# Optimization experiments

Hardware: AMD Instinct MI355X
Metric: run time of the kernel (lower is better)

Reference implementation:

```python
import jax, jax.numpy as jnp
from jax import lax

D_MODEL = 1024
BATCH = 4
SEQ = 4096
DEPTH = 2

HEAD_DIM = 64
MOBA_HEADS = 4
MOBA_BLOCK = 256
MOBA_TOPK = 3
MOBA_QCHUNK = 128
LRU_WIDTH = 256
LRU_BLOCKS = 4
LRU_BLOCK_DIM = LRU_WIDTH // LRU_BLOCKS
CONV_WIDTH = 4
LRU_C = 8.0
DIL_HEADS = 4
DIL_CONFIGS = ((128, 1), (512, 4), (2048, 16))
DIL_QBLOCK = 128
GLA_HEADS = 4
GLA_DK = 32
GLA_DV = 64
GLA_LOWRANK = 16
GLA_TAU = 16.0
GLA_CHUNK = 32

ROPE_THETA = 10000.0
LN_EPS = 1e-5
NEG = -1e30
MOD_SCALE = 0.1

A_W = MOBA_HEADS * HEAD_DIM
B_W = LRU_WIDTH
C_W = DIL_HEADS * HEAD_DIM
D_KW = GLA_HEADS * GLA_DK
D_W = GLA_HEADS * GLA_DV
D_MIX = A_W + B_W + C_W + D_W
COLS = (('a_q', A_W), ('a_k', A_W), ('a_v', A_W), ('a_g', A_W),
        ('b_x', B_W), ('b_g', B_W),
        ('c_q', C_W), ('c_k', C_W), ('c_v', C_W), ('c_g', C_W),
        ('d_q', D_KW), ('d_k', D_KW), ('d_v', D_W), ('d_g', D_W), ('d_r', GLA_LOWRANK))
D_IN = sum(w for _, w in COLS)
DEEPNORM_ALPHA = (2 * DEPTH) ** 0.25
DEEPNORM_BETA = (8 * DEPTH) ** -0.25


F32 = jnp.float32


def _layer_norm(x, g=None, b=None):
    xf = x.astype(F32)
    mu = jnp.mean(xf, -1, keepdims=True)
    var = jnp.mean(jnp.square(xf - mu), -1, keepdims=True)
    y = (xf - mu) * lax.rsqrt(var + LN_EPS)
    if g is not None:
        y = y * g + b
    return y.astype(x.dtype)


def _softmax_lse(s):
    m = jnp.max(s, -1, keepdims=True)
    e = jnp.exp(s - m)
    zsum = jnp.sum(e, -1, keepdims=True)
    return e / zsum, (m + jnp.log(zsum))[..., 0]


def _heads(z, n, dh):
    B, S, _ = z.shape
    return z.reshape(B, S, n, dh)


def _to_bhsd(t):
    return t.transpose(0, 2, 1, 3)


def _rope(x, pos):
    half = x.shape[-1] // 2
    inv = ROPE_THETA ** (-jnp.arange(half, dtype=F32) / half)
    ang = pos.astype(F32)[..., None] * inv
    cos = jnp.cos(ang)[:, :, None, :]
    sin = jnp.sin(ang)[:, :, None, :]
    xf = x.astype(F32)
    x1, x2 = xf[..., :half], xf[..., half:]
    return jnp.concatenate([x1 * cos - x2 * sin, x1 * sin + x2 * cos], -1).astype(x.dtype)


def _moba(q, k, v):
    B, H, S, hd = q.shape
    nb = -(-S // MOBA_BLOCK)
    sp = nb * MOBA_BLOCK
    padw = ((0, 0), (0, 0), (0, sp - S), (0, 0))
    qp = jnp.pad(q, padw).astype(F32) * hd ** -0.5
    kp = jnp.pad(k, padw).astype(F32)
    vp = jnp.pad(v, padw).astype(F32)
    qb = qp.reshape(B, H, nb, MOBA_BLOCK, hd)
    kb = kp.reshape(B, H, nb, MOBA_BLOCK, hd)
    vb = vp.reshape(B, H, nb, MOBA_BLOCK, hd)
    causal = jnp.tril(jnp.ones((MOBA_BLOCK, MOBA_BLOCK), bool))
    s_own = jnp.where(causal, jnp.einsum('bhnqd,bhnkd->bhnqk', qb, kb), NEG)
    p_own, lse_own = _softmax_lse(s_own)
    o_own = jnp.einsum('bhnqk,bhnkd->bhnqd', p_own, vb).reshape(B, H, sp, hd)
    lse_own = lse_own.reshape(B, H, sp)
    topk = min(MOBA_TOPK, nb - 1)
    if topk == 0:
        return o_own[:, :, :S].astype(q.dtype)
    qblk = jnp.arange(sp) // MOBA_BLOCK
    k_mean = jnp.mean(kb, axis=3)
    gate = jnp.einsum('bhsd,bhnd->bhsn', qp, k_mean)
    gate = jnp.where(jnp.arange(nb)[None, :] < qblk[:, None], gate, NEG)
    _, sel = lax.top_k(gate, topk)
    valid = sel < qblk[:, None]
    nc = sp // MOBA_QCHUNK

    def to_chunks(t):
        return jnp.moveaxis(t.reshape(B, H, nc, MOBA_QCHUNK, t.shape[-1]), 2, 0)

    bi = jnp.arange(B)[:, None, None, None]
    hi = jnp.arange(H)[None, :, None, None]

    def chunk(args):
        qc, selc, validc = args
        kg = kb[bi, hi, selc]
        vg = vb[bi, hi, selc]
        s = jnp.einsum('bhqd,bhqnkd->bhqnk', qc, kg)
        s = jnp.where(validc[..., None], s, NEG).reshape(B, H, MOBA_QCHUNK, topk * MOBA_BLOCK)
        p, lse = _softmax_lse(s)
        o = jnp.einsum('bhqnk,bhqnkd->bhqd', p.reshape(B, H, MOBA_QCHUNK, topk, MOBA_BLOCK), vg)
        return o, lse

    o_sel, lse_sel = lax.map(chunk, (to_chunks(qp), to_chunks(sel), to_chunks(valid)))
    o_sel = jnp.moveaxis(o_sel, 0, 2).reshape(B, H, sp, hd)
    lse_sel = jnp.moveaxis(lse_sel, 0, 2).reshape(B, H, sp)
    m = jnp.maximum(lse_own, lse_sel)
    w_own = jnp.exp(lse_own - m)
    w_sel = jnp.exp(lse_sel - m)
    o = (w_own[..., None] * o_own + w_sel[..., None] * o_sel) / (w_own + w_sel)[..., None]
    return o[:, :, :S].astype(q.dtype)


def _dilated_branch(q, k, v, window, dil):
    B, H, S, hd = q.shape
    n_steps = window // dil
    QB = DIL_QBLOCK
    L = -(-S // (dil * QB)) * QB
    sp = L * dil
    nb = L // QB

    def regroup(t):
        t = jnp.pad(t, ((0, 0), (0, 0), (0, sp - S), (0, 0)))
        return t.reshape(B, H, L, dil, hd).transpose(0, 1, 3, 2, 4).reshape(B, H, dil, nb, QB, hd)

    def prev_block(t):
        return jnp.pad(t[:, :, :, :-1], ((0, 0), (0, 0), (0, 0), (1, 0), (0, 0), (0, 0)))

    qb, kb, vb = regroup(q), regroup(k), regroup(v)
    kk = jnp.concatenate([prev_block(kb), kb], axis=4)
    vv = jnp.concatenate([prev_block(vb), vb], axis=4)
    qi = jnp.arange(QB)[:, None]
    kj = jnp.arange(2 * QB)[None, :]
    dist = qi + QB - kj
    band = (dist >= 0) & (dist <= n_steps)
    first = (jnp.arange(nb) == 0)[:, None, None] & (kj < QB)[None]
    valid = band[None] & ~first
    s = jnp.where(valid, jnp.einsum('bhrnqd,bhrnkd->bhrnqk', qb, kk), NEG)
    p, lse = _softmax_lse(s)
    o = jnp.einsum('bhrnqk,bhrnkd->bhrnqd', p, vv)
    o = o.reshape(B, H, dil, L, hd).transpose(0, 1, 3, 2, 4).reshape(B, H, sp, hd)[:, :, :S]
    lse = lse.reshape(B, H, dil, L).transpose(0, 1, 3, 2).reshape(B, H, sp)[:, :, :S]
    return o, lse


def _dilated(q, k, v):
    hd = q.shape[-1]
    qf = q.astype(F32) * hd ** -0.5
    kf = k.astype(F32)
    vf = v.astype(F32)
    outs, lses = [], []
    for window, dil in DIL_CONFIGS:
        o, l = _dilated_branch(qf, kf, vf, window, dil)
        outs.append(o)
        lses.append(l)
    wts = jax.nn.softmax(jnp.stack(lses, 0), axis=0)
    o = jnp.einsum('cbhs,cbhsd->bhsd', wts, jnp.stack(outs, 0))
    return o.astype(q.dtype)


def _causal_conv(x, w, b):
    C = x.shape[-1]
    y = lax.conv_general_dilated(x, w[:, None, :], window_strides=(1,),
                                 padding=[(CONV_WIDTH - 1, 0)],
                                 dimension_numbers=('NWC', 'WIO', 'NWC'),
                                 feature_group_count=C)
    return y + b


def _rg_lru(x, w_a, b_a, w_x, b_x, lam):
    B, S, W = x.shape
    xb = x.reshape(B, S, LRU_BLOCKS, LRU_BLOCK_DIM)
    r = jax.nn.sigmoid(jnp.einsum('bsgi,gio->bsgo', xb, w_a).reshape(B, S, W) + b_a).astype(F32)
    i = jax.nn.sigmoid(jnp.einsum('bsgi,gio->bsgo', xb, w_x).reshape(B, S, W) + b_x).astype(F32)
    log_a = -LRU_C * r * jax.nn.softplus(-lam.astype(F32))
    a = jnp.exp(log_a)
    u = jnp.sqrt(-jnp.expm1(2.0 * log_a)) * (i * x.astype(F32))

    def combine(left, right):
        a1, b1 = left
        a2, b2 = right
        return a1 * a2, a2 * b1 + b2

    _, h = lax.associative_scan(combine, (a, u), axis=1)
    return h.astype(x.dtype)


def _gla(q, k, v, log_alpha):
    B, H, S, dk = q.shape
    dv = v.shape[-1]
    C = GLA_CHUNK
    nc = S // C

    def rs(t):
        return t.astype(F32).reshape(B, H, nc, C, t.shape[-1])

    qc = rs(q) * dk ** -0.5
    kc, vc, gc = rs(k), rs(v), rs(log_alpha)
    bcum = jnp.cumsum(gc, axis=3)
    causal = jnp.tril(jnp.ones((C, C), bool))
    diff = bcum[..., :, None, :] - bcum[..., None, :, :]
    decay = jnp.exp(jnp.where(causal[..., None], diff, NEG))
    A = jnp.einsum('bhnid,bhnjd,bhnijd->bhnij', qc, kc, decay)
    o_intra = jnp.einsum('bhnij,bhnjv->bhniv', A, vc)
    q_in = qc * jnp.exp(bcum)
    b_last = bcum[..., -1:, :]
    kv = jnp.einsum('bhnjd,bhnjv->bhndv', kc * jnp.exp(b_last - bcum), vc)
    chunk_decay = jnp.exp(b_last[..., 0, :])

    def step(state, inp):
        qi, kvi, dec = inp
        o = jnp.einsum('bhid,bhdv->bhiv', qi, state)
        return dec[..., None] * state + kvi, o

    xs = (jnp.moveaxis(q_in, 2, 0), jnp.moveaxis(kv, 2, 0), jnp.moveaxis(chunk_decay, 2, 0))
    _, o_inter = lax.scan(step, jnp.zeros((B, H, dk, dv), F32), xs)
    o = o_intra + jnp.moveaxis(o_inter, 0, 2)
    return o.reshape(B, H, S, dv)


def _layer(x, c, pos, w_mod, b_mod, w_in, conv_w, conv_b, lru_wa, lru_ba, lru_wx, lru_bx,
           lru_lam, gla_wr, gla_br, gla_gn, w_out, ln_g, ln_b):
    B, S, _ = x.shape
    shift, scale, gate = jnp.split(c @ w_mod + b_mod, 3, axis=-1)
    u = _layer_norm(x) * (1 + scale[:, None]) + shift[:, None]
    z = u @ w_in
    p = {}
    off = 0
    for name, w in COLS:
        p[name] = z[..., off:off + w]
        off += w
    qa = _rope(_heads(p['a_q'], MOBA_HEADS, HEAD_DIM), pos)
    ka = _rope(_heads(p['a_k'], MOBA_HEADS, HEAD_DIM), pos)
    va = _heads(p['a_v'], MOBA_HEADS, HEAD_DIM)
    ya = _moba(_to_bhsd(qa), _to_bhsd(ka), _to_bhsd(va)).transpose(0, 2, 1, 3).reshape(B, S, A_W)
    yb = _rg_lru(_causal_conv(p['b_x'], conv_w, conv_b), lru_wa, lru_ba, lru_wx, lru_bx, lru_lam)
    qc = _rope(_heads(p['c_q'], DIL_HEADS, HEAD_DIM), pos)
    kc = _rope(_heads(p['c_k'], DIL_HEADS, HEAD_DIM), pos)
    vc = _heads(p['c_v'], DIL_HEADS, HEAD_DIM)
    yc = _dilated(_to_bhsd(qc), _to_bhsd(kc), _to_bhsd(vc)).transpose(0, 2, 1, 3).reshape(B, S, C_W)
    log_alpha = jax.nn.log_sigmoid((p['d_r'] @ gla_wr + gla_br).astype(F32)) / GLA_TAU
    yd = _gla(_to_bhsd(_heads(p['d_q'], GLA_HEADS, GLA_DK)),
              _to_bhsd(_heads(p['d_k'], GLA_HEADS, GLA_DK)),
              _to_bhsd(_heads(p['d_v'], GLA_HEADS, GLA_DV)),
              _to_bhsd(_heads(log_alpha, GLA_HEADS, GLA_DK)))
    yd = yd * lax.rsqrt(jnp.mean(yd * yd, -1, keepdims=True) + LN_EPS) * gla_gn.astype(F32)
# ... rest of the reference not shown
```

## Files before the change

kernel.hip:

```cpp
#include <hip/hip_runtime.h>
#include <hip/hip_cooperative_groups.h>
#include <cstdio>
#include <cstdint>
namespace cg = cooperative_groups;

typedef unsigned short bf16_t;
typedef short bf16x8 __attribute__((ext_vector_type(8)));
typedef short bf16x4 __attribute__((ext_vector_type(4)));
typedef float f32x4 __attribute__((ext_vector_type(4)));
typedef unsigned u32x4 __attribute__((ext_vector_type(4)));
typedef unsigned u32x2 __attribute__((ext_vector_type(2)));

constexpr int D = 1024, NB = 4, S = 4096, T = NB * S, DEPTH = 2;
constexpr int DIN = 3344, ZP = 3344, NPAD = 3456;
constexpr int C_AQ = 0, C_AK = 256, C_AV = 512, C_AG = 768, C_BX = 1024, C_BG = 1280, C_CQ = 1536, C_CK = 1792,
              C_CV = 2048, C_CG = 2304, C_DQ = 2560, C_DK = 2688, C_DV = 2816, C_DG = 3072, C_DR = 3328;
constexpr float DN_ALPHA = 1.4142135623730951f;
constexpr int LDP = 72;
constexpr int SMEM_BYTES = 65536;
constexpr int BIG = 1000000;

constexpr size_t WS_CTL = 0;
constexpr size_t WS_CNT = 16384;
constexpr size_t WS_WINT = 32768;
constexpr size_t WS_WOUTT = WS_WINT + (size_t)DEPTH * NPAD * 1024 * 2;
constexpr size_t WS_MOD = WS_WOUTT + (size_t)DEPTH * 1024 * 1024 * 2;
constexpr size_t WS_COS = WS_MOD + (size_t)DEPTH * NB * 3072 * 4;
constexpr size_t WS_SIN = WS_COS + (size_t)T * 32 * 4;
constexpr size_t WS_U = WS_SIN + (size_t)T * 32 * 4;
constexpr size_t WS_Z = WS_U + (size_t)T * 1024 * 2;
constexpr size_t WS_KPART = WS_Z + (size_t)T * ZP * 2;
constexpr size_t WS_DILO = WS_KPART + (size_t)256 * 256 * 4;
constexpr size_t WS_DILL = WS_DILO + (size_t)3 * T * 256 * 2;
constexpr size_t WS_GKV = WS_DILL + (size_t)3 * T * 4 * 4;
constexpr size_t WS_GDEC = WS_GKV + (size_t)2048 * 2048 * 4;
constexpr size_t WS_LH = WS_GDEC + (size_t)2048 * 32 * 4;
constexpr size_t WS_LP = WS_LH + (size_t)T * 256 * 4;
constexpr size_t WS_LC = WS_LP + (size_t)T * 256 * 4;
constexpr size_t WS_LWT = WS_LC + (size_t)NB * 128 * 256 * 4;
constexpr size_t WS_END = WS_LWT + (size_t)DEPTH * 2 * 4 * 64 * 64 * 2;

struct Params {
    const float *x, *c; const int* pos;
    const float *w_mod, *b_mod, *w_in, *conv_w, *conv_b, *lru_wa, *lru_ba, *lru_wx, *lru_bx, *lru_lam, *gla_wr, *gla_br, *gla_gn, *w_out, *ln_g, *ln_b;
    float* out; unsigned char* ws;
};

__device__ __forceinline__ float bf2f(bf16_t h) { return __uint_as_float(((unsigned)h) << 16); }
typedef __bf16 hbf16x2 __attribute__((ext_vector_type(2)));
typedef float f32x2 __attribute__((ext_vector_type(2)));
__device__ __forceinline__ unsigned pack2(float a, float b) { f32x2 v = {a, b}; hbf16x2 r = __builtin_convertvector(v, hbf16x2); return __builtin_bit_cast(unsigned, r); }
__device__ __forceinline__ bf16_t f2bf(float f) { return (bf16_t)(pack2(f, 0.f) & 0xffffu); }
__device__ __forceinline__ float silu_f(float x) { return x / (1.f + __expf(-x)); }
__device__ __forceinline__ float sigmoid_f(float x) { return 1.f / (1.f + __expf(-x)); }
__device__ __forceinline__ int tid_opq() { int t = threadIdx.x; asm volatile("" : "+v"(t)); return t; }
__device__ __forceinline__ float wsum(float v) {
#pragma unroll
    for (int o = 32; o; o >>= 1) v += __shfl_xor(v, o);
    return v;
}

#define XB_TMO      128
#define XB_XCNT(j)  (256  + 64 * (j))
#define XB_XSUB(j)  (1280 + 64 * (j))
#define XB_XGEN(j)  (2304 + 64 * (j))
#define XB_TOP      3328
#define XB_TOPGEN   3392
#define XCD_BAR_WORDS 3456
#define XB_SPIN_CAP (1u << 18)
#define LAS __attribute__((address_space(3)))
__device__ __forceinline__ unsigned xb_ld(unsigned* p)              { return __hip_atomic_load(p, __ATOMIC_RELAXED, __HIP_MEMORY_SCOPE_AGENT); }
__device__ __forceinline__ unsigned xb_add(unsigned* p, unsigned v) { return __hip_atomic_fetch_add(p, v, __ATOMIC_RELAXED, __HIP_MEMORY_SCOPE_AGENT); }
__device__ __forceinline__ unsigned xb_xcc_id() { return (unsigned)__builtin_amdgcn_s_getreg((3 << 11) | 20) & 0xFu; }
#define XB_SPIN(cond, bar) do { unsigned _sp = 0; while (cond) { __builtin_amdgcn_s_sleep(1); \
    if ((++_sp & 255u) == 0u) { if (xb_ld(&(bar)[XB_TMO])) break; if (_sp > XB_SPIN_CAP) { atomicAdd(&(bar)[XB_TMO], 1u); break; } } } } while (0)
struct XcdBarrier { unsigned* bar; unsigned x; volatile LAS unsigned* st; };
__device__ __forceinline__ XcdBarrier xcd_barrier_post(unsigned* bar, volatile LAS unsigned* st) {
    XcdBarrier b; b.bar = bar; b.x = xb_xcc_id(); b.st = st;
    if (threadIdx.x == 0) (void)xb_add(&bar[XB_XCNT(b.x)], 1u);
    return b;
}
__device__ __forceinline__ void xcd_barrier_complete(unsigned* bar, unsigned x, unsigned& nloc, unsigned& nx) {
    const unsigned G = gridDim.x * gridDim.y * gridDim.z;
    unsigned sum, cnt, mine, sp = 0u;
    for (;;) {
        sum = 0u; cnt = 0u; mine = 0u;
#pragma unroll
        for (unsigned j = 0; j < 16; ++j) { const unsigned c = xb_ld(&bar[XB_XCNT(j)]); sum += c; cnt += (c > 0u) ? 1u : 0u; mine = (j == x) ? c : mine; }
        if (sum == G) break;
        __builtin_amdgcn_s_sleep(1);
        if ((++sp & 255u) == 0u) { if (xb_ld(&bar[XB_TMO])) break; if (sp > XB_SPIN_CAP) { atomicAdd(&bar[XB_TMO], 1u); break; } }
    }
    nloc = mine > 0u ? mine : 1u; nx = cnt > 0u ? cnt : 1u;
}
__device__ __forceinline__ void xcd_barrier(const XcdBarrier& b) {
    asm volatile("s_waitcnt vmcnt(0)" ::: "memory");
    __syncthreads();
    if (threadIdx.x == 0) {
        unsigned* bar = b.bar;
        __builtin_amdgcn_s_waitcnt(0);
        unsigned nloc = b.st[0], nx = b.st[1];
        if (nloc == 0u) { xcd_barrier_complete(bar, b.x, nloc, nx); b.st[0] = nloc; b.st[1] = nx; }
        const unsigned old = xb_add(&bar[XB_XSUB(b.x)], 1u);
        const unsigned gen = old / nloc;
        if (old + 1u == (gen + 1u) * nloc) {
            __builtin_amdgcn_fence(__ATOMIC_RELEASE, "agent");
            asm volatile("s_waitcnt vmcnt(0)" ::: "memory");
            const unsigned og = xb_add(&bar[XB_TOP], 1u);
            const unsigned tg = og / nx;
            if (og + 1u == (tg + 1u) * nx) xb_add(&bar[XB_TOPGEN], 1u);
            else XB_SPIN(xb_ld(&bar[XB_TOPGEN]) == tg, bar);
            __builtin_amdgcn_fence(__ATOMIC_ACQUIRE, "agent");
            xb_add(&bar[XB_XGEN(b.x)], 1u);
            asm volatile("s_waitcnt vmcnt(0)" ::: "memory");
        } else {
            XB_SPIN(xb_ld(&bar[XB_XGEN(b.x)]) == gen, bar);
            __builtin_amdgcn_fence(__ATOMIC_ACQUIRE, "agent");
            asm volatile("s_waitcnt vmcnt(0)" ::: "memory");
        }
    }
    __syncthreads();
}
__device__ __forceinline__ int next_item(unsigned* ctr, volatile int* slot) {
    __syncthreads();
    if (threadIdx.x == 0) *slot = (int)atomicAdd(ctr, 1u);
    __syncthreads();
    return *slot;
}

__device__ void prologue_phase(const Params& p, char* smem) {
    const int t = tid_opq();
    bf16_t* WinT = (bf16_t*)(p.ws + WS_WINT); bf16_t* WoutT = (bf16_t*)(p.ws + WS_WOUTT);
    float* mod = (float*)(p.ws + WS_MOD); float* cosT = (float*)(p.ws + WS_COS); float* sinT = (float*)(p.ws + WS_SIN);
    float* tl = (float*)smem;
    constexpr int N_TIN = DEPTH * 16 * 54, N_TOUT = DEPTH * 16 * 16, N_MOD = DEPTH * 192, N_ROPE = T * 32 / 256, N_LWT = DEPTH * 2 * 4 * 64 * 64 / 256;
    constexpr int NITEMS = N_TIN + N_TOUT + N_MOD + N_ROPE + N_LWT;
    for (int it = blockIdx.x; it < NITEMS; it += gridDim.x) {
        if (it < N_TIN + N_TOUT) {
            const float* src; bf16_t* dst; int ncols, kt, nt;
            if (it < N_TIN) { int l = it / (16 * 54), r = it % (16 * 54); kt = r / 54; nt = r % 54; src = p.w_in + (size_t)l * 1024 * DIN; dst = WinT + (size_t)l * NPAD * 1024; ncols = DIN; }
            else { int i2 = it - N_TIN; int l = i2 / 256, r = i2 % 256; kt = r / 16; nt = r % 16; src = p.w_out + (size_t)l * 1024 * 1024; dst = WoutT + (size_t)l * 1024 * 1024; ncols = 1024; }
            __syncthreads();
            { const int c = t & 63, r0 = t >> 6; const int n = nt * 64 + c;
#pragma unroll
              for (int i = 0; i < 16; ++i) { int r = r0 + 4 * i; tl[r * 65 + c] = (n < ncols) ? src[(size_t)(kt * 64 + r) * ncols + n] : 0.f; } }
            __syncthreads();
            { const int kk = t & 63, n0 = t >> 6;
#pragma unroll
              for (int i = 0; i < 16; ++i) { int n = n0 + 4 * i; dst[(size_t)(nt * 64 + n) * 1024 + kt * 64 + kk] = f2bf(tl[kk * 65 + n]); } }
        } else if (it < N_TIN + N_TOUT + N_MOD) {
            const int i2 = it - N_TIN - N_TOUT; const int l = i2 / 192, jg = i2 % 192;
            const int jj = t & 15, ks = t >> 4; const int j = jg * 16 + jj;
            float a0 = 0.f, a1 = 0.f, a2 = 0.f, a3 = 0.f;
            const float* wm = p.w_mod + (size_t)l * 1024 * 3072 + j;
#pragma unroll 8
            for (int k = ks * 64; k < ks * 64 + 64; ++k) { float wv = wm[(size_t)k * 3072]; a0 += p.c[k] * wv; a1 += p.c[1024 + k] * wv; a2 += p.c[2048 + k] * wv; a3 += p.c[3072 + k] * wv; }
            __syncthreads();
            tl[(0 * 16 + ks) * 16 + jj] = a0; tl[(1 * 16 + ks) * 16 + jj] = a1; tl[(2 * 16 + ks) * 16 + jj] = a2; tl[(3 * 16 + ks) * 16 + jj] = a3;
            __syncthreads();
            if (t < 64) { const int b = t >> 4, j2 = t & 15; float s = 0.f;
#pragma unroll
              for (int k2 = 0; k2 < 16; ++k2) s += tl[(b * 16 + k2) * 16 + j2];
              mod[((size_t)l * NB + b) * 3072 + jg * 16 + j2] = s + p.b_mod[l * 3072 + jg * 16 + j2]; }
        } else if (it >= N_TIN + N_TOUT + N_MOD + N_ROPE) {
            const int e = (it - N_TIN - N_TOUT - N_MOD - N_ROPE) * 256 + t;
            const int in = e & 63, out = (e >> 6) & 63, g = (e >> 12) & 3, mat = (e >> 14) & 1, l = e >> 15;
            const float* src = mat ? p.lru_wx : p.lru_wa;
            ((bf16_t*)(p.ws + WS_LWT))[e] = f2bf(src[l * 16384 + g * 4096 + in * 64 + out]);
        } else {
            const int i2 = it - N_TIN - N_TOUT - N_MOD; const int e = i2 * 256 + t; const int tok = e >> 5, f = e & 31;
            const float inv = exp2f(-(float)f * (13.287712379549449f / 32.f));
            const float ang = (float)p.pos[tok] * inv;
            double rev = (double)ang * 0.15915494309189535; rev -= __builtin_rint(rev);
            const float rr = (float)rev; cosT[e] = __builtin_amdgcn_cosf(rr); sinT[e] = __builtin_amdgcn_sinf(rr);
        }
    }
}

__device__ void ln_phase(const Params& p, int l) {
    const int t = tid_opq(), lane = t & 63, w = t >> 6;
    bf16_t* ubuf = (bf16_t*)(p.ws + WS_U); const float* mod = (const float*)(p.ws + WS_MOD);
    for (int rg = blockIdx.x; rg < T / 16; rg += gridDim.x) {
        f32x4 v[4][4];
#pragma unroll
        for (int r = 0; r < 4; ++r) { const int row = rg * 16 + w * 4 + r; const float* src = (l <= 1) ? p.x + (size_t)row * 1024 : p.out + (size_t)row * 1024;
#pragma unroll
            for (int i = 0; i < 4; ++i) v[r][i] = *(const f32x4*)(src + i * 256 + lane * 4);
            if (l > 0) {
                const bf16_t* yr = (const bf16_t*)(p.ws + WS_Z) + (size_t)row * 1024; const float* gate = mod + ((size_t)(l - 1) * NB + row / S) * 3072 + 2048;
#pragma unroll
                for (int i = 0; i < 4; ++i) { const u32x2 yv = *(const u32x2*)(yr + i * 256 + lane * 4); const f32x4 g1 = *(const f32x4*)(gate + i * 256 + lane * 4) + 1.f;
                    const f32x4 yf = {__uint_as_float(yv.x << 16), __uint_as_float(yv.x & 0xffff0000u), __uint_as_float(yv.y << 16), __uint_as_float(yv.y & 0xffff0000u)};
                    v[r][i] = v[r][i] * DN_ALPHA + g1 * yf; }
            } }
#pragma unroll
        for (int r = 0; r < 4; ++r) {
            const int row = rg * 16 + w * 4 + r; const int b = row / S;
            if (l > 0) {
                float s = 0.f;
#pragma unroll
                for (int i = 0; i < 4; ++i) s += (v[r][i][0] + v[r][i][1]) + (v[r][i][2] + v[r][i][3]);
                const float mu = wsum(s) * (1.f / 1024.f); float q = 0.f;
#pragma unroll
                for (int i = 0; i < 4; ++i) { f32x4 d = v[r][i] - mu; q += (d[0] * d[0] + d[1] * d[1]) + (d[2] * d[2] + d[3] * d[3]); }
                const float rstd = rsqrtf(wsum(q) * (1.f / 1024.f) + 1e-5f);
#pragma unroll
                for (int i = 0; i < 4; ++i) { const f32x4 g = *(const f32x4*)(p.ln_g + (l - 1) * 1024 + i * 256 + lane * 4), bb = *(const f32x4*)(p.ln_b + (l - 1) * 1024 + i * 256 + lane * 4);
                    v[r][i] = (v[r][i] - mu) * rstd * g + bb; *(f32x4*)(p.out + (size_t)row * 1024 + i * 256 + lane * 4) = v[r][i]; }
            }
            if (l < DEPTH) {
                float s = 0.f;
#pragma unroll
                for (int i = 0; i < 4; ++i) s += (v[r][i][0] + v[r][i][1]) + (v[r][i][2] + v[r][i][3]);
                const float mu = wsum(s) * (1.f / 1024.f); float q = 0.f;
#pragma unroll
                for (int i = 0; i < 4; ++i) { f32x4 d = v[r][i] - mu; q += (d[0] * d[0] + d[1] * d[1]) + (d[2] * d[2] + d[3] * d[3]); }
                const float rstd = rsqrtf(wsum(q) * (1.f / 1024.f) + 1e-5f);
                const float* mb = mod + ((size_t)l * NB + b) * 3072;
#pragma unroll
                for (int i = 0; i < 4; ++i) { const int col = i * 256 + lane * 4; const f32x4 sh = *(const f32x4*)(mb + col), sc = *(const f32x4*)(mb + 1024 + col);
                    f32x4 u = (v[r][i] - mu) * rstd * (sc + 1.f) + sh; u32x2 pk; pk.x = pack2(u[0], u[1]); pk.y = pack2(u[2], u[3]);
                    *(u32x2*)(ubuf + (size_t)row * 1024 + col) = pk; }
            }
        }
    }
}

__device__ __forceinline__ int lds_off(int r, int c8) {
    const int st = (r >> 4) * 2 + (c8 >> 2); const int ob = (r & 15) * 64 + (c8 & 3) * 16;
    return st * 1024 + (ob ^ (((ob >> 9) & 1) << 5));
}
struct RegSet { u32x4 a[4], b[4]; };
__device__ __forceinline__ void gemm_tile(const bf16_t* __restrict__ A, const bf16_t* __restrict__ Bt, int tm, int tn, bool first, bool has_next, int ntm, int ntn,
                                          char* sm, f32x4 (&acc)[4][4], RegSet& r0, RegSet& r1) {
    const int t = tid_opq(), lane = t & 63, w = t >> 6, wm = w >> 1, wn = w & 1, r16 = lane & 15, quad = lane >> 4;
    const int lrow = t >> 3, lch = t & 7;
    constexpr int BUF = 32768;
    const unsigned loff = (unsigned)(lrow * 1024 + lch * 8);
    const bf16_t* At0 = A + (size_t)tm * (128 * 1024); const bf16_t* Bt0 = Bt + (size_t)tn * (128 * 1024);
    const bf16_t* At1 = A + (size_t)ntm * (128 * 1024); const bf16_t* Bt1 = Bt + (size_t)ntn * (128 * 1024);
#define Ag (At0 + loff)
#define Bg (Bt0 + loff)
#define nAg (At1 + loff)
#define nBg (Bt1 + loff)
    int woff[4];
#pragma unroll
    for (int i = 0; i < 4; ++i) woff[i] = lds_off(lrow + 32 * i, lch);
    const int fo = lds_off(r16, quad);
#pragma unroll
    for (int a = 0; a < 4; ++a)
#pragma unroll
        for (int b = 0; b < 4; ++b) acc[a][b] = (f32x4){0.f, 0.f, 0.f, 0.f};
    if (first) {
#pragma unroll
        for (int i = 0; i < 4; ++i) { r0.a[i] = *(const u32x4*)(Ag + (size_t)i * 32 * 1024); r0.b[i] = *(const u32x4*)(Bg + (size_t)i * 32 * 1024); }
#pragma unroll
        for (int i = 0; i < 4; ++i) { r1.a[i] = *(const u32x4*)(Ag + (size_t)i * 32 * 1024 + 64); r1.b[i] = *(const u32x4*)(Bg + (size_t)i * 32 * 1024 + 64); }
        __syncthreads();
#pragma unroll
        for (int i = 0; i < 4; ++i) { *(u32x4*)(sm + woff[i]) = r0.a[i]; *(u32x4*)(sm + 16384 + woff[i]) = r0.b[i]; }
#pragma unroll
        for (int i = 0; i < 4; ++i) { r0.a[i] = *(const u32x4*)(Ag + (size_t)i * 32 * 1024 + 128); r0.b[i] = *(const u32x4*)(Bg + (size_t)i * 32 * 1024 + 128); }
    }
    __syncthreads();
    auto step = [&](int kt, RegSet& rs) {
        const char* sA = sm + (kt & 1) * BUF; const char* sB = sA + 16384;
        char* nA = sm + ((kt + 1) & 1) * BUF; char* nB = nA + 16384;
        if (kt + 1 < 16 || has_next) {
#pragma unroll
            for (int i = 0; i < 4; ++i) { *(u32x4*)(nA + woff[i]) = rs.a[i]; *(u32x4*)(nB + woff[i]) = rs.b[i]; }
        }
        if (kt + 3 < 16) {
#pragma unroll
            for (int i = 0; i < 4; ++i) { rs.a[i] = *(const u32x4*)(Ag + (size_t)i * 32 * 1024 + (kt + 3) * 64); rs.b[i] = *(const u32x4*)(Bg + (size_t)i * 32 * 1024 + (kt + 3) * 64); }
        } else if (has_next) {
#pragma unroll
            for (int i = 0; i < 4; ++i) { rs.a[i] = *(const u32x4*)(nAg + (size_t)i * 32 * 1024 + (kt - 13) * 64); rs.b[i] = *(const u32x4*)(nBg + (size_t)i * 32 * 1024 + (kt - 13) * 64); }
        }
        __builtin_amdgcn_sched_barrier(0);
#pragma unroll
        for (int ks = 0; ks < 2; ++ks) {
            bf16x8 af[4], bfr[4];
#pragma unroll
            for (int mt = 0; mt < 4; ++mt) af[mt] = *(const bf16x8*)(sA + ((wm * 4 + mt) * 2 + ks) * 1024 + fo);
#pragma unroll
            for (int nt = 0; nt < 4; ++nt) bfr[nt] = *(const bf16x8*)(sB + ((wn * 4 + nt) * 2 + ks) * 1024 + fo);
#pragma unroll
            for (int mt = 0; mt < 4; ++mt)
#pragma unroll
                for (int nt = 0; nt < 4; ++nt) acc[mt][nt] = __builtin_amdgcn_mfma_f32_16x16x32_bf16(bfr[nt], af[mt], acc[mt][nt], 0, 0, 0);
        }
        __syncthreads();
    };
    for (int k2 = 0; k2 < 8; ++k2) { step(2 * k2, r1); step(2 * k2 + 1, r0); }
#undef Ag
#undef Bg
#undef nAg
#undef nBg
}

__device__ void g1_phase(const Params& p, int l, char* smem) {
    const int t = tid_opq(), lane = t & 63, w = t >> 6, wm = w >> 1, wn = w & 1, r16 = lane & 15, quad = lane >> 4;
    char* sm = smem; char* sC = smem + 32768;
    const bf16_t* ubuf = (const bf16_t*)(p.ws + WS_U); const bf16_t* WinT = (const bf16_t*)(p.ws + WS_WINT) + (size_t)l * NPAD * 1024;
    bf16_t* z = (bf16_t*)(p.ws + WS_Z); float* kpart = (float*)(p.ws + WS_KPART);
    const float* cosT = (const float*)(p.ws + WS_COS); const float* sinT = (const float*)(p.ws + WS_SIN);
    const bool xo = (gridDim.x & 7) == 0; const int xcd = blockIdx.x & 7, nloc = xo ? (int)(gridDim.x >> 3) : (int)gridDim.x, j0 = xo ? (int)(blockIdx.x >> 3) : (int)blockIdx.x;
    const int lim = xo ? 16 * 27 : 128 * 27;
    RegSet r0, r1;
    for (int L = j0; L < lim; L += nloc) {
        const int tm = xo ? xcd * 16 + (L & 15) : L / 27, tn = xo ? (L >> 4) : L % 27;
        const int L2 = L + nloc; const bool has_next = L2 < lim;
        const int ntm = has_next ? (xo ? xcd * 16 + (L2 & 15) : L2 / 27) : tm, ntn = has_next ? (xo ? (L2 >> 4) : L2 % 27) : tn;
        f32x4 acc[4][4];
        gemm_tile(ubuf, WinT, tm, tn, L == j0, has_next, ntm, ntn, sm, acc, r0, r1);
        const bool rope = (tn < 4) || (tn >= 12 && tn < 16);
        if (rope) {
#pragma unroll
            for (int mt = 0; mt < 4; ++mt) {
                const int tok = tm * 128 + wm * 64 + mt * 16 + r16;
#pragma unroll
                for (int nt = 0; nt < 2; ++nt) {
                    const f32x4 cs = *(const f32x4*)(cosT + (size_t)tok * 32 + nt * 16 + quad * 4), sn = *(const f32x4*)(sinT + (size_t)tok * 32 + nt * 16 + quad * 4);
                    const f32x4 x1 = acc[mt][nt], x2 = acc[mt][nt + 2];
                    acc[mt][nt] = x1 * cs - x2 * sn; acc[mt][nt + 2] = x1 * sn + x2 * cs;
                }
            }
        }
        if (tn == 2 || tn == 3) {
#pragma unroll
            for (int nt = 0; nt < 4; ++nt) {
                f32x4 sv = (acc[0][nt] + acc[1][nt]) + (acc[2][nt] + acc[3][nt]);
#pragma unroll
                for (int jj = 0; jj < 4; ++jj) { float sx = sv[jj]; sx += __shfl_xor(sx, 1); sx += __shfl_xor(sx, 2); sx += __shfl_xor(sx, 4); sx += __shfl_xor(sx, 8); sv[jj] = sx; }
                if (r16 == 0) *(f32x4*)(kpart + (size_t)(tm * 2 + wm) * 256 + (tn - 2) * 128 + wn * 64 + nt * 16 + quad * 4) = sv;
            }
        }
#pragma unroll
        for (int mt = 0; mt < 4; ++mt)
#pragma unroll
            for (int nt = 0; nt < 4; ++nt) { u32x2 pk; pk.x = pack2(acc[mt][nt][0], acc[mt][nt][1]); pk.y = pack2(acc[mt][nt][2], acc[mt][nt][3]);
                const int row = wm * 64 + mt * 16 + r16; const int c16 = wn * 8 + nt * 2 + (quad >> 1);
                *(u32x2*)(sC + row * 256 + ((c16 ^ (row & 15)) << 4) + (quad & 1) * 8) = pk; }
        __syncthreads();
#pragma unroll
        for (int i = 0; i < 8; ++i) { const int c = t + 256 * i; const int row = c >> 4, ch = c & 15; const int col = tn * 128 + ch * 8;
            if (col < DIN) *(u32x4*)(z + (size_t)(tm * 128 + row) * ZP + col) = *(const u32x4*)(sC + row * 256 + ((ch ^ (row & 15)) << 4)); }
    }
}

__device__ void g2_phase(const Params& p, int l, char* smem) {
    const int t = tid_opq(), lane = t & 63, w = t >> 6, wm = w >> 1, wn = w & 1, r16 = lane & 15, quad = lane >> 4;
    char* sm = smem; char* sC = smem + 32768;
    const bf16_t* mix = (const bf16_t*)(p.ws + WS_U); const bf16_t* WoutT = (const bf16_t*)(p.ws + WS_WOUTT) + (size_t)l * 1024 * 1024;
    bf16_t* ybuf = (bf16_t*)(p.ws + WS_Z);
    const bool xo = (gridDim.x & 7) == 0; const int xcd = blockIdx.x & 7, nloc = xo ? (int)(gridDim.x >> 3) : (int)gridDim.x, j0 = xo ? (int)(blockIdx.x >> 3) : (int)blockIdx.x;
    const int lim = xo ? 16 * 8 : 128 * 8;
    RegSet r0, r1;
    for (int L = j0; L < lim; L += nloc) {
        const int tm = xo ? xcd * 16 + (L & 15) : (L >> 3), tn = xo ? (L >> 4) : (L & 7);
        const int L2 = L + nloc; const bool has_next = L2 < lim;
        const int ntm = has_next ? (xo ? xcd * 16 + (L2 & 15) : (L2 >> 3)) : tm, ntn = has_next ? (xo ? (L2 >> 4) : (L2 & 7)) : tn;
        f32x4 acc[4][4];
        gemm_tile(mix, WoutT, tm, tn, L == j0, has_next, ntm, ntn, sm, acc, r0, r1);
#pragma unroll
        for (int mt = 0; mt < 4; ++mt)
#pragma unroll
            for (int nt = 0; nt < 4; ++nt) { u32x2 pk; pk.x = pack2(acc[mt][nt][0], acc[mt][nt][1]); pk.y = pack2(acc[mt][nt][2], acc[mt][nt][3]);
                const int row = wm * 64 + mt * 16 + r16; const int c16 = wn * 8 + nt * 2 + (quad >> 1);
                *(u32x2*)(sC + row * 256 + ((c16 ^ (row & 15)) << 4) + (quad & 1) * 8) = pk; }
        __syncthreads();
#pragma unroll
        for (int i = 0; i < 8; ++i) { const int c = t + 256 * i; const int row = c >> 4, ch = c & 15;
            *(u32x4*)(ybuf + (size_t)(tm * 128 + row) * 1024 + tn * 128 + ch * 8) = *(const u32x4*)(sC + row * 256 + ((ch ^ (row & 15)) << 4)); }
    }
}

constexpr float ATT_SC = 0.18033688011112042f;
template <int QT>
__device__ __forceinline__ void attn_tile(const bf16_t* sK, const bf16_t* sV, const bf16x8 (&qf)[QT][2], int lo, int hi, bool full, bool hasq, bool qfl0, bool qfl1,
                                          float (&m)[QT], float (&l)[QT], f32x4 (&O)[QT][4], int wq0) {
    const int lane = tid_opq() & 63, r16 = lane & 15, quad = lane >> 4;
    f32x4 s[QT][4];
#pragma unroll
    for (int a = 0; a < QT; ++a)
#pragma unroll
        for (int b = 0; b < 4; ++b) s[a][b] = (f32x4){0.f, 0.f, 0.f, 0.f};
#pragma unroll
    for (int ks = 0; ks < 2; ++ks)
#pragma unroll
        for (int k16 = 0; k16 < 4; ++k16) {
            const bf16x8 kf = *(const bf16x8*)(sK + (k16 * 16 + r16) * LDP + ks * 32 + quad * 8);
#pragma unroll
            for (int qt = 0; qt < QT; ++qt) s[qt][k16] = __builtin_amdgcn_mfma_f32_16x16x32_bf16(kf, qf[qt][ks], s[qt][k16], 0, 0, 0);
        }
#pragma unroll
    for (int qt = 0; qt < QT; ++qt) {
        const int ql = wq0 + qt * 16 + r16; const bool qfl = qt ? qfl1 : qfl0;
        if (!full) {
#pragma unroll
            for (int k16 = 0; k16 < 4; ++k16)
#pragma unroll
                for (int j = 0; j < 4; ++j) { const int dd = ql - (k16 * 16 + quad * 4 + j); const bool valid = dd >= lo && dd <= hi; s[qt][k16][j] = valid ? s[qt][k16][j] : -1e30f; }
        }
        if (hasq) {
#pragma unroll
            for (int k16 = 0; k16 < 4; ++k16)
#pragma unroll
                for (int j = 0; j < 4; ++j) s[qt][k16][j] = qfl ? s[qt][k16][j] : -1e30f;
        }
        float mx = -1e30f;
#pragma unroll
        for (int k16 = 0; k16 < 4; ++k16) mx = fmaxf(mx, fmaxf(fmaxf(s[qt][k16][0], s[qt][k16][1]), fmaxf(s[qt][k16][2], s[qt][k16][3])));
        mx = fmaxf(mx, __shfl_xor(mx, 16)); mx = fmaxf(mx, __shfl_xor(mx, 32));
        const float mn = fmaxf(m[qt], mx); const float alpha = __builtin_amdgcn_exp2f((m[qt] - mn) * ATT_SC); m[qt] = mn;
        const float mb = (mn < -1e29f) ? 0.f : mn * ATT_SC;
        float ps = 0.f;
#pragma unroll
        for (int k16 = 0; k16 < 4; ++k16)
#pragma unroll
            for (int j = 0; j < 4; ++j) { const float pv = __builtin_amdgcn_exp2f(s[qt][k16][j] * ATT_SC - mb); ps += pv; s[qt][k16][j] = pv; }
        l[qt] = l[qt] * alpha + ps;
#pragma unroll
        for (int dt = 0; dt < 4; ++dt) O[qt][dt] = O[qt][dt] * alpha;
    }
#pragma unroll
    for (int G = 0; G < 2; ++G) {
        bf16x8 pf[QT];
#pragma unroll
        for (int qt = 0; qt < QT; ++qt) {
            const unsigned a0 = pack2(s[qt][G * 2][0], s[qt][G * 2][1]), a1 = pack2(s[qt][G * 2][2], s[qt][G * 2][3]);
            const unsigned a2 = pack2(s[qt][G * 2 + 1][0], s[qt][G * 2 + 1][1]), a3 = pack2(s[qt][G * 2 + 1][2], s[qt][G * 2 + 1][3]);
            u32x4 pk = {a0, a1, a2, a3}; pf[qt] = __builtin_bit_cast(bf16x8, pk);
        }
#pragma unroll
        for (int dt = 0; dt < 4; ++dt) {
            const bf16_t* v0p = sV + (G * 32 + quad * 4 + (r16 >> 2)) * LDP + dt * 16 + (r16 & 3) * 4;
            const bf16x4 v0 = __builtin_amdgcn_ds_read_tr16_b64_v4i16((__attribute__((address_space(3))) bf16x4*)(v0p));
            const bf16x4 v1 = __builtin_amdgcn_ds_read_tr16_b64_v4i16((__attribute__((address_space(3))) bf16x4*)(v0p + 16 * LDP));
            const bf16x8 vf = {v0[0], v0[1], v0[2], v0[3], v1[0], v1[1], v1[2], v1[3]};
#pragma unroll
            for (int qt = 0; qt < QT; ++qt) O[qt][dt] = __builtin_amdgcn_mfma_f32_16x16x32_bf16(vf, pf[qt], O[qt][dt], 0, 0, 0);
        }
    }
}

__device__ void attn_item(const Params& p, int kind, int idx, char* smem) {
    const int t = tid_opq(), lane = t & 63, w = t >> 6, r16 = lane & 15, quad = lane >> 4;
    bf16_t* sK = (bf16_t*)smem; bf16_t* sV = sK + 64 * LDP;
    float* kmean = (float*)(smem + 18432); float* gates = (float*)(smem + 22528); unsigned* selm = (unsigned*)(smem + 30720);
    int4* desc = (int4*)(smem + 31232); int* misc = (int*)(smem + 32320);
    const bf16_t* z = (const bf16_t*)(p.ws + WS_Z);
    int b, h, qbase, stride, qcol, kcol, vcol, cfg = 0;
    __syncthreads();
    if (kind == 0) {
        const int n = 15 - (idx >> 5); const int rem = idx & 31; b = rem >> 3; h = (rem >> 1) & 3; const int qh = rem & 1;
        qbase = b * S + n * 256 + qh * 128; stride = 1; qcol = C_AQ + h * 64; kcol = C_AK + h * 64; vcol = C_AV + h * 64;
        const float* kpart = (const float*)(p.ws + WS_KPART);
        for (int e = t; e < n * 64; e += 256) { const int j = e >> 6, d = e & 63; const float* kp = kpart + (size_t)(b * 64 + j * 4) * 256 + h * 64 + d;
            kmean[e] = ((kp[0] + kp[256]) + (kp[512] + kp[768])) * (1.f / 256.f); }
        if (t == 0) misc[1] = 0;
        __syncthreads();
        {
            const int ql = t >> 1, half = t & 1; const bf16_t* qp = z + (size_t)(qbase + ql) * ZP + qcol;
            float g[8];
#pragma unroll
            for (int jj = 0; jj < 8; ++jj) g[jj] = 0.f;
#pragma unroll 1
            for (int dc = 0; dc < 8; ++dc) {
                const u32x4 qv = *(const u32x4*)(qp + dc * 8); float qq[8];
#pragma unroll
                for (int e = 0; e < 4; ++e) { qq[2 * e] = __uint_as_float(qv[e] << 16); qq[2 * e + 1] = __uint_as_float(qv[e] & 0xffff0000u); }
#pragma unroll
                for (int jj = 0; jj < 8; ++jj) { const int j = half + 2 * jj; if (j < n) { const float* km = kmean + j * 64 + dc * 8;
#pragma unroll
                    for (int e = 0; e < 8; ++e) g[jj] += qq[e] * km[e]; } }
            }
#pragma unroll
            for (int jj = 0; jj < 8; ++jj) gates[ql * 16 + half + 2 * jj] = g[jj];
        }
        __syncthreads();
        if (t < 128) {
            unsigned msk = 0;
            for (int k = 0; k < 3 && k < n; ++k) { float best = -3.0e38f; int bi = -1;
                for (int j = 0; j < n; ++j) if (!((msk >> j) & 1u)) { const float gv = gates[t * 16 + j]; if (gv > best) { best = gv; bi = j; } }
                if (bi >= 0) msk |= 1u << bi; }
            selm[t] = msk; atomicOr((unsigned*)&misc[1], msk);
        }
        __syncthreads();
        if (t == 0) {
            int nd = 0; const unsigned bm = (unsigned)misc[1];
            for (int kt = 0; kt <= qh * 2 + 1; ++kt) desc[nd++] = make_int4(b * S + n * 256 + kt * 64, kt * 64 - qh * 128, BIG, -1);
            for (int j = 0; j < n; ++j) if ((bm >> j) & 1u) for (int kt = 0; kt < 4; ++kt) desc[nd++] = make_int4(b * S + j * 256 + kt * 64, -BIG, BIG, j);
            misc[0] = nd;
        }
    } else {
        cfg = idx >> 9; const int rem = idx & 511; b = rem >> 7; h = (rem >> 5) & 3; const int rb = rem & 31;
        const int dil = 1 << (2 * cfg); const int res = rb & (dil - 1), blk = rb >> (2 * cfg);
        qbase = b * S + blk * 128 * dil + res; stride = dil; qcol = C_CQ + h * 64; kcol = C_CK + h * 64; vcol = C_CV + h * 64;
        if (t < 128) selm[t] = 0xffffffffu;
        if (t == 0) { int nd = 0; for (int kt = (blk == 0 ? 2 : 0); kt < 4; ++kt) desc[nd++] = make_int4(b * S + (blk * 128 - 128 + kt * 64) * dil + res, kt * 64 - 128, kt * 64, -1); misc[0] = nd; }
    }
    __syncthreads();
    const int nd = misc[0];
    bf16x8 qf[2][2];
#pragma unroll
    for (int qt = 0; qt < 2; ++qt)
#pragma unroll
        for (int ks = 0; ks < 2; ++ks) qf[qt][ks] = *(const bf16x8*)(z + (size_t)(qbase + (w * 32 + qt * 16 + r16) * stride) * ZP + qcol + ks * 32 + quad * 8);
    const unsigned sel0 = selm[w * 32 + r16], sel1 = selm[w * 32 + 16 + r16];
    float m[2] = {-1e30f, -1e30f}, l[2] = {0.f, 0.f}; f32x4 O[2][4];
#pragma unroll
    for (int a = 0; a < 2; ++a)
#pragma unroll
        for (int c = 0; c < 4; ++c) O[a][c] = (f32x4){0.f, 0.f, 0.f, 0.f};
    const int lrow = t >> 2, lch = (t & 3) * 2;
    u32x4 rk0, rk1, rv0, rv1;
    if (nd > 0) { const int4 d = desc[0]; const bf16_t* rp = z + (size_t)(d.x + lrow * stride) * ZP + lch * 8;
        rk0 = *(const u32x4*)(rp + kcol); rk1 = *(const u32x4*)(rp + kcol + 8); rv0 = *(const u32x4*)(rp + vcol); rv1 = *(const u32x4*)(rp + vcol + 8); }
    for (int i = 0; i < nd; ++i) {
        __syncthreads();
        *(u32x4*)(sK + lrow * LDP + lch * 8) = rk0; *(u32x4*)(sK + lrow * LDP + lch * 8 + 8) = rk1;
        *(u32x4*)(sV + lrow * LDP + lch * 8) = rv0; *(u32x4*)(sV + lrow * LDP + lch * 8 + 8) = rv1;
        __syncthreads();
        if (i + 1 < nd) { const int4 d = desc[i + 1]; const bf16_t* rp = z + (size_t)(d.x + lrow * stride) * ZP + lch * 8;
            rk0 = *(const u32x4*)(rp + kcol); rk1 = *(const u32x4*)(rp + kcol + 8); rv0 = *(const u32x4*)(rp + vcol); rv1 = *(const u32x4*)(rp + vcol + 8); }
        const int4 d = desc[i];
        bool need = (w * 32 + 31 >= d.y) && (w * 32 - 63 <= d.z);
        bool q0 = true, q1 = true;
        if (d.w >= 0) { q0 = (sel0 >> d.w) & 1u; q1 = (sel1 >> d.w) & 1u; need = need && (__ballot(q0 || q1) != 0ull); }
        const bool full = (w * 32 - 63 >= d.y) && (w * 32 + 31 <= d.z);
        if (need) attn_tile<2>(sK, sV, qf, d.y, d.z, full, d.w >= 0, q0, q1, m, l, O, w * 32);
    }
#pragma unroll
    for (int qt = 0; qt < 2; ++qt) {
        float lt = l[qt]; lt += __shfl_xor(lt, 16); lt += __shfl_xor(lt, 32);
        const float inv = 1.f / lt; const size_t tok = (size_t)(qbase + (w * 32 + qt * 16 + r16) * stride);
        if (kind == 0) {
            bf16_t* mix = (bf16_t*)(p.ws + WS_U);
#pragma unroll
            for (int dt = 0; dt < 4; ++dt) { const int d0 = dt * 16 + quad * 4; const u32x2 gv = *(const u32x2*)(z + tok * ZP + C_AG + h * 64 + d0);
                const float g0 = __uint_as_float(gv.x << 16), g1 = __uint_as_float(gv.x & 0xffff0000u), g2 = __uint_as_float(gv.y << 16), g3 = __uint_as_float(gv.y & 0xffff0000u);
                u32x2 o; o.x = pack2(O[qt][dt][0] * inv * silu_f(g0), O[qt][dt][1] * inv * silu_f(g1)); o.y = pack2(O[qt][dt][2] * inv * silu_f(g2), O[qt][dt][3] * inv * silu_f(g3));
                *(u32x2*)(mix + tok * 1024 + h * 64 + d0) = o; }
        } else {
            bf16_t* dilo = (bf16_t*)(p.ws + WS_DILO); float* dill = (float*)(p.ws + WS_DILL);
#pragma unroll
            for (int dt = 0; dt < 4; ++dt) { const int d0 = dt * 16 + quad * 4; u32x2 o; o.x = pack2(O[qt][dt][0] * inv, O[qt][dt][1] * inv); o.y = pack2(O[qt][dt][2] * inv, O[qt][dt][3] * inv);
                *(u32x2*)(dilo + ((size_t)cfg * T + tok) * 256 + h * 64 + d0) = o; }
            if (quad == 0) dill[((size_t)cfg * T + tok) * 4 + h] = m[qt] * 0.125f + __logf(lt);
        }
    }
}

__device__ void moba_item(const Params& p, int idx, char* smem, bf16_t* outp) {
    const int t = tid_opq(), lane = t & 63, w = t >> 6, r16 = lane & 15, quad = lane >> 4;
    bf16_t* sK = (bf16_t*)smem; bf16_t* sV = sK + 64 * LDP;
    float* stO = (float*)(smem + 18432);
    float* kmean = (float*)(smem + 18432); float* gates = (float*)(smem + 22528);
    float* stM = (float*)(smem + 53248); float* stL = (float*)(smem + 53760);
    unsigned* selm = (unsigned*)(smem + 54272); unsigned char* lists = (unsigned char*)(smem + 54784);
    int* cnt = (int*)(smem + 56832); int4* desc = (int4*)(smem + 56960); int* misc = (int*)(smem + 59008);
    const bf16_t* z = (const bf16_t*)(p.ws + WS_Z);
    const int n = 15 - (idx >> 5); const int rem = idx & 31; const int b = rem >> 3, h = (rem >> 1) & 3, qh = rem & 1;
    const int qbase = b * S + n * 256 + qh * 128, qcol = C_AQ + h * 64, kcol = C_AK + h * 64, vcol = C_AV + h * 64;
    __syncthreads();
    {
        const float* kpart = (const float*)(p.ws + WS_KPART);
        for (int e = t; e < n * 64; e += 256) { const int j = e >> 6, d = e & 63; const float* kp = kpart + (size_t)(b * 64 + j * 4) * 256 + h * 64 + d;
            kmean[e] = ((kp[0] + kp[256]) + (kp[512] + kp[768])) * (1.f / 256.f); }
        if (t < 16) cnt[t] = 0;
        __syncthreads();
        {
            const int ql = t >> 1, half = t & 1; const bf16_t* qp = z + (size_t)(qbase + ql) * ZP + qcol;
            float g[8];
#pragma unroll
            for (int jj = 0; jj < 8; ++jj) g[jj] = 0.f;
#pragma unroll 1
            for (int dc = 0; dc < 8; ++dc) {
                const u32x4 qv = *(const u32x4*)(qp + dc * 8); float qq[8];
#pragma unroll
                for (int e = 0; e < 4; ++e) { qq[2 * e] = __uint_as_float(qv[e] << 16); qq[2 * e + 1] = __uint_as_float(qv[e] & 0xffff0000u); }
#pragma unroll
                for (int jj = 0; jj < 8; ++jj) { const int j = half + 2 * jj; if (j < n) { const float* km = kmean + j * 64 + dc * 8;
#pragma unroll
                    for (int e = 0; e < 8; ++e) g[jj] += qq[e] * km[e]; } }
            }
#pragma unroll
            for (int jj = 0; jj < 8; ++jj) gates[ql * 16 + half + 2 * jj] = g[jj];
        }
        __syncthreads();
        if (t < 128) {
            unsigned msk = 0;
            for (int k = 0; k < 3 && k < n; ++k) { float best = -3.0e38f; int bi = -1;
                for (int j = 0; j < n; ++j) if (!((msk >> j) & 1u)) { const float gv = gates[t * 16 + j]; if (gv > best) { best = gv; bi = j; } }
                if (bi >= 0) msk |= 1u << bi; }
            selm[t] = msk;
            for (int j = 0; j < n; ++j) if ((msk >> j) & 1u) { const int pos = atomicAdd(&cnt[j], 1); lists[j * 128 + pos] = (unsigned char)t; }
        }
        __syncthreads();
        if (t < 128) { for (int j = 0; j < n; ++j) { const int cj = cnt[j]; if (t >= cj && t < ((cj + 15) & ~15)) lists[j * 128 + t] = 255; } }
        if (t == 0) {
            int nd = 0;
            for (int kt = 0; kt <= qh * 2 + 1; ++kt) desc[nd++] = make_int4(b * S + n * 256 + kt * 64, kt * 64 - qh * 128, BIG, -1);
            misc[1] = nd;
            for (int j = 0; j < n; ++j) { const int ntl = (cnt[j] + 15) >> 4;
                for (int ps = 0; ps * 4 < ntl; ++ps) for (int kt = 0; kt < 4; ++kt) desc[nd++] = make_int4(b * S + j * 256 + kt * 64, ps, kt, j); }
            misc[0] = nd;
        }
    }
    __syncthreads();
    const int nd = misc[0], nown = misc[1];
    const int lrow = t >> 2, lch = (t & 3) * 2;
    u32x4 rk0, rk1, rv0, rv1;
    { const int4 d = desc[0]; const bf16_t* rp = z + (size_t)(d.x + lrow) * ZP + lch * 8;
      rk0 = *(const u32x4*)(rp + kcol); rk1 = *(const u32x4*)(rp + kcol + 8); rv0 = *(const u32x4*)(rp + vcol); rv1 = *(const u32x4*)(rp + vcol + 8); }
// ... 404 lines not shown
```

Before: 1.064 ms.

## Interleave LDS stores and global prefetch with MFMAs in GEMM mainloop

Restructures the GEMM k-loop to hold a single register set with prefetch distance 2 instead of 3. LDS writes and global loads for the next stage are interleaved between MFMA groups, and the second k-slice fragments are loaded while the first slice's MFMAs run. The main and tail iterations are specialised at compile time, and the g1 tile ordering per XCD is changed to walk 8-row groups across column tiles for better L2 reuse. This aims to cut register pressure and hide memory latency behind matrix math, at the cost of less prefetch slack and finer sched_barrier constraints.

```diff
diff --git a/kernel.hip b/kernel.hip
--- a/kernel.hip
+++ b/kernel.hip
@@ -2,6 +2,7 @@
 #include <hip/hip_cooperative_groups.h>
 #include <cstdio>
 #include <cstdint>
+#include <type_traits>
 namespace cg = cooperative_groups;
 
 typedef unsigned short bf16_t;
@@ -243,9 +244,8 @@
 #define Bg (Bt0 + loff)
 #define nAg (At1 + loff)
 #define nBg (Bt1 + loff)
-    int woff[4];
-#pragma unroll
-    for (int i = 0; i < 4; ++i) woff[i] = lds_off(lrow + 32 * i, lch);
+    const int woff0 = lds_off(lrow, lch);
+#define woff(i) (woff0 + 4096 * (i))
     const int fo = lds_off(r16, quad);
 #pragma unroll
     for (int a = 0; a < 4; ++a)
@@ -254,49 +254,53 @@
     if (first) {
 #pragma unroll
         for (int i = 0; i < 4; ++i) { r0.a[i] = *(const u32x4*)(Ag + (size_t)i * 32 * 1024); r0.b[i] = *(const u32x4*)(Bg + (size_t)i * 32 * 1024); }
-#pragma unroll
-        for (int i = 0; i < 4; ++i) { r1.a[i] = *(const u32x4*)(Ag + (size_t)i * 32 * 1024 + 64); r1.b[i] = *(const u32x4*)(Bg + (size_t)i * 32 * 1024 + 64); }
-        __syncthreads();
-#pragma unroll
-        for (int i = 0; i < 4; ++i) { *(u32x4*)(sm + woff[i]) = r0.a[i]; *(u32x4*)(sm + 16384 + woff[i]) = r0.b[i]; }
-#pragma unroll
-        for (int i = 0; i < 4; ++i) { r0.a[i] = *(const u32x4*)(Ag + (size_t)i * 32 * 1024 + 128); r0.b[i] = *(const u32x4*)(Bg + (size_t)i * 32 * 1024 + 128); }
-    }
-    __syncthreads();
-    auto step = [&](int kt, RegSet& rs) {
+        __syncthreads();
+#pragma unroll
+        for (int i = 0; i < 4; ++i) { *(u32x4*)(sm + woff(i)) = r0.a[i]; *(u32x4*)(sm + 16384 + woff(i)) = r0.b[i]; }
+#pragma unroll
+        for (int i = 0; i < 4; ++i) { r0.a[i] = *(const u32x4*)(Ag + (size_t)i * 32 * 1024 + 64); r0.b[i] = *(const u32x4*)(Bg + (size_t)i * 32 * 1024 + 64); }
+    }
+    __syncthreads();
+    auto step = [&](auto main_tag, int kt) {
+        constexpr bool MAIN = decltype(main_tag)::value;
         const char* sA = sm + (kt & 1) * BUF; const char* sB = sA + 16384;
         char* nA = sm + ((kt + 1) & 1) * BUF; char* nB = nA + 16384;
-        if (kt + 1 < 16 || has_next) {
-#pragma unroll
-            for (int i = 0; i < 4; ++i) { *(u32x4*)(nA + woff[i]) = rs.a[i]; *(u32x4*)(nB + woff[i]) = rs.b[i]; }
-        }
-        if (kt + 3 < 16) {
-#pragma unroll
-            for (int i = 0; i < 4; ++i) { rs.a[i] = *(const u32x4*)(Ag + (size_t)i * 32 * 1024 + (kt + 3) * 64); rs.b[i] = *(const u32x4*)(Bg + (size_t)i * 32 * 1024 + (kt + 3) * 64); }
-        } else if (has_next) {
-#pragma unroll
-            for (int i = 0; i < 4; ++i) { rs.a[i] = *(const u32x4*)(nAg + (size_t)i * 32 * 1024 + (kt - 13) * 64); rs.b[i] = *(const u32x4*)(nBg + (size_t)i * 32 * 1024 + (kt - 13) * 64); }
-        }
-        __builtin_amdgcn_sched_barrier(0);
-#pragma unroll
-        for (int ks = 0; ks < 2; ++ks) {
-            bf16x8 af[4], bfr[4];
-#pragma unroll
-            for (int mt = 0; mt < 4; ++mt) af[mt] = *(const bf16x8*)(sA + ((wm * 4 + mt) * 2 + ks) * 1024 + fo);
-#pragma unroll
-            for (int nt = 0; nt < 4; ++nt) bfr[nt] = *(const bf16x8*)(sB + ((wn * 4 + nt) * 2 + ks) * 1024 + fo);
-#pragma unroll
-            for (int mt = 0; mt < 4; ++mt)
-#pragma unroll
-                for (int nt = 0; nt < 4; ++nt) acc[mt][nt] = __builtin_amdgcn_mfma_f32_16x16x32_bf16(bfr[nt], af[mt], acc[mt][nt], 0, 0, 0);
+        const bool wr = MAIN || kt + 1 < 16 || has_next;
+        const bool own = MAIN || kt + 2 < 16;
+        const bf16_t* la = own ? Ag + (kt + 2) * 64 : nAg + (kt - 14) * 64; const bf16_t* lb = own ? Bg + (kt + 2) * 64 : nBg + (kt - 14) * 64;
+        {
+            bf16x8 af[2][4], bfr[2][4];
+#pragma unroll
+            for (int mt = 0; mt < 4; ++mt) af[0][mt] = *(const bf16x8*)(sA + ((wm * 4 + mt) * 2 + 0) * 1024 + fo);
+#pragma unroll
+            for (int nt = 0; nt < 4; ++nt) bfr[0][nt] = *(const bf16x8*)(sB + ((wn * 4 + nt) * 2 + 0) * 1024 + fo);
+#pragma unroll
+            for (int ks = 0; ks < 2; ++ks) {
+#pragma unroll
+                for (int mt = 0; mt < 4; ++mt) {
+#pragma unroll
+                    for (int nt = 0; nt < 4; ++nt) acc[mt][nt] = __builtin_amdgcn_mfma_f32_16x16x32_bf16(bfr[ks][nt], af[ks][mt], acc[mt][nt], 0, 0, 0);
+                    const int i = ks * 2 + (mt >> 1);
+                    __builtin_amdgcn_sched_barrier(0);
+                    if (ks == 0) { af[1][mt] = *(const bf16x8*)(sA + ((wm * 4 + mt) * 2 + 1) * 1024 + fo); bfr[1][mt] = *(const bf16x8*)(sB + ((wn * 4 + mt) * 2 + 1) * 1024 + fo); }
+                    if ((mt & 1) == 0) { if (wr) *(u32x4*)(nA + woff(i)) = r0.a[i]; if (own || has_next) r0.a[i] = *(const u32x4*)(la + (size_t)i * 32 * 1024); }
+                    else               { if (wr) *(u32x4*)(nB + woff(i)) = r0.b[i]; if (own || has_next) r0.b[i] = *(const u32x4*)(lb + (size_t)i * 32 * 1024); }
+                    __builtin_amdgcn_sched_barrier(0);
+                }
+            }
         }
         __syncthreads();
     };
-    for (int k2 = 0; k2 < 8; ++k2) { step(2 * k2, r1); step(2 * k2 + 1, r0); }
+    {
+        std::true_type mt_; std::false_type tl_;
+        for (int kt = 0; kt < 14; ++kt) step(mt_, kt);
+        step(tl_, 14); step(tl_, 15);
+    }
 #undef Ag
 #undef Bg
 #undef nAg
 #undef nBg
+#undef woff
 }
 
 __device__ void g1_phase(const Params& p, int l, char* smem) {
@@ -309,9 +313,9 @@
     const int lim = xo ? 16 * 27 : 128 * 27;
     RegSet r0, r1;
     for (int L = j0; L < lim; L += nloc) {
-        const int tm = xo ? xcd * 16 + (L & 15) : L / 27, tn = xo ? (L >> 4) : L % 27;
+        const int tm = xo ? xcd * 16 + (L / 216) * 8 + (L & 7) : L / 27, tn = xo ? ((L % 216) >> 3) : L % 27;
         const int L2 = L + nloc; const bool has_next = L2 < lim;
-        const int ntm = has_next ? (xo ? xcd * 16 + (L2 & 15) : L2 / 27) : tm, ntn = has_next ? (xo ? (L2 >> 4) : L2 % 27) : tn;
+        const int ntm = has_next ? (xo ? xcd * 16 + (L2 / 216) * 8 + (L2 & 7) : L2 / 27) : tm, ntn = has_next ? (xo ? ((L2 % 216) >> 3) : L2 % 27) : tn;
         f32x4 acc[4][4];
         gemm_tile(ubuf, WinT, tm, tn, L == j0, has_next, ntm, ntn, sm, acc, r0, r1);
         const bool rope = (tn < 4) || (tn >= 12 && tn < 16);
```

After: 990.6 us. 1.07x faster.
